# Performance work log

Measured on AMD Instinct MI355X. Metric: run time of the kernel, lower is better.

## Reference

```python
import jax, jax.numpy as jnp
from jax import lax

D_MODEL = 1024
BATCH = 8
SEQ = 2048
DEPTH = 2
DEC_BATCH = 128
DEC_SEQ = 4

D_LRU = D_MODEL // 2
LRU_BLOCKS = 8
LRU_BW = D_LRU // LRU_BLOCKS
CONV_W = 4
LRU_C = 8.0
D_RWKV = D_MODEL - D_LRU
RWKV_HEAD = 64
RWKV_HEADS = D_RWKV // RWKV_HEAD
R_DECAY = 64
R_ICLR = 64
R_GATE = 128
D_MIX = D_LRU + D_RWKV
RWKV_PROJ_W = 3 * D_RWKV + R_DECAY + R_ICLR + R_GATE
IN_W = 2 * D_LRU + RWKV_PROJ_W
D_FF = 256 * ((8 * D_MODEL // 3 + 255) // 256)
N_MOD = 9
NORM_EPS = 1e-6
GN_EPS = 64e-5
L2_EPS = 1e-12


def _rms(x, g):
    xf = x.astype(jnp.float32)
    y = xf * lax.rsqrt(jnp.mean(xf * xf, axis=-1, keepdims=True) + NORM_EPS)
    return (y * g.astype(jnp.float32)).astype(x.dtype)


def _modulate(h, shift, scale):
    return h * (1 + scale[:, None, :]) + shift[:, None, :]


def _swiglu(h, w_gate, w_up, w_down):
    return (jax.nn.silu(h @ w_gate) * (h @ w_up)) @ w_down


def _linear_scan(a, b, h0):
    b = b.at[:, 0].add(a[:, 0] * h0)

    def combine(left, right):
        a_l, b_l = left
        a_r, b_r = right
        return a_l * a_r, a_r * b_l + b_r

    _, h = lax.associative_scan(combine, (a, b), axis=1)
    return h


def _wkv7(S0, r, w, k, v, a, b):
    def step(S, inp):
        r_t, w_t, k_t, v_t, a_t, b_t = inp
        sa = jnp.einsum("bhvk,bhk->bhv", S, a_t)
        S = S * w_t[:, :, None, :] + sa[..., None] * b_t[:, :, None, :] + v_t[..., None] * k_t[:, :, None, :]
        return S, jnp.einsum("bhvk,bhk->bhv", S, r_t)

    xs = tuple(jnp.moveaxis(t, 1, 0) for t in (r, w, k, v, a, b))
    S, ys = lax.scan(step, S0, xs)
    return jnp.moveaxis(ys, 0, 1), S


def _rglru_group(xb, gb, conv_buf, h0, p):
    B, T, _ = xb.shape
    f32 = jnp.float32
    xpad = jnp.concatenate([conv_buf.astype(xb.dtype), xb], axis=1)
    cw = p["lru_conv_w"]
    xc = xpad[:, CONV_W - 1:] * cw[CONV_W - 1] + p["lru_conv_b"]
    for j in range(CONV_W - 1):
        xc = xc + xpad[:, j:j + T] * cw[j]
    xcb = xc.reshape(B, T, LRU_BLOCKS, LRU_BW)
    gate_x = jax.nn.sigmoid((jnp.einsum("btnc,ncd->btnd", xcb, p["lru_wx"]).reshape(B, T, D_LRU) + p["lru_bx"]).astype(f32))
    gate_a = jax.nn.sigmoid((jnp.einsum("btnc,ncd->btnd", xcb, p["lru_wa"]).reshape(B, T, D_LRU) + p["lru_ba"]).astype(f32))
    log_a = -LRU_C * gate_a * jax.nn.softplus(-p["lru_lambda"].astype(f32))
    a = jnp.exp(log_a)
    b = jnp.sqrt(-jnp.expm1(2.0 * log_a)) * gate_x * xc.astype(f32)
    h = _linear_scan(a, b, h0.astype(f32))
    y = (h * jax.nn.gelu(gb.astype(f32))).astype(xb.dtype)
    return y, xpad[:, T:], h[:, -1]


def _rwkv7_group(pr, shift_buf, S0, p):
    B, T, _ = pr.shape
    f32 = jnp.float32
    prev = jnp.concatenate([shift_buf[:, None, :].astype(pr.dtype), pr[:, :-1]], axis=1)
    xs = pr + (prev - pr) * p["rwkv_mu"]
    o1, o2, o3 = D_RWKV, 2 * D_RWKV, 3 * D_RWKV
    o4, o5 = o3 + R_DECAY, o3 + R_DECAY + R_ICLR
    r, k, v = xs[..., :o1], xs[..., o1:o2], xs[..., o2:o3]
    wd, ad, gd = xs[..., o3:o4], xs[..., o4:o5], xs[..., o5:]
    w_log = -jax.nn.softplus(-(p["rwkv_w0"] + jnp.tanh(wd) @ p["rwkv_w2"]).astype(f32)) - 0.5
    decay = jnp.exp(-jnp.exp(w_log))
    a_rate = jax.nn.sigmoid((p["rwkv_a0"] + ad @ p["rwkv_a2"]).astype(f32))
    g = (jax.nn.sigmoid(gd) @ p["rwkv_g2"]).astype(f32)

    def heads(t):
        return t.reshape(B, T, RWKV_HEADS, RWKV_HEAD)

    kf = k.astype(f32)
    kk = heads(kf * p["rwkv_k_k"])
    kk = kk / jnp.maximum(jnp.sqrt(jnp.sum(kk * kk, axis=-1, keepdims=True)), L2_EPS)
    kf = kf * (1.0 + (a_rate - 1.0) * p["rwkv_k_a"])
    rh, kh, vh = heads(r.astype(f32)), heads(kf), heads(v.astype(f32))
    y, S = _wkv7(S0.astype(f32), rh, heads(decay), kh, vh, -kk, kk * heads(a_rate))
    mu = jnp.mean(y, axis=-1, keepdims=True)
    var = jnp.mean(jnp.square(y - mu), axis=-1, keepdims=True)
    yn = ((y - mu) * lax.rsqrt(var + GN_EPS)).reshape(B, T, D_RWKV) * p["rwkv_ln_w"] + p["rwkv_ln_b"]
    bonus = jnp.sum(rh * kh * p["rwkv_r_k"], axis=-1, keepdims=True) * vh
    out = (yn + bonus.reshape(B, T, D_RWKV)) * g
    return out.astype(pr.dtype), pr[:, -1], S


def _mixer(h, conv_buf, h0, shift_buf, S0, p):
    proj = h @ p["w_in"]
    y_lru, n_conv, n_h = _rglru_group(proj[..., :D_LRU], proj[..., D_LRU:2 * D_LRU], conv_buf, h0, p)
    y_rw, n_shift, n_S = _rwkv7_group(proj[..., 2 * D_LRU:], shift_buf, S0, p)
    out = jnp.concatenate([y_lru, y_rw], axis=-1) @ p["w_out"]
    return out, (n_conv, n_h, n_shift, n_S)


def _trunk(x, c, conv, hst, shift, wkv, params, final_norm):
    cs = jax.nn.silu(c)
    outs = ([], [], [], [])
    for l in range(DEPTH):
        p = {name: arr[l] for name, arr in params.items()}
        mod = cs @ p["w_ada"] + p["b_ada"]
        sh1, sc1, g1, sh2, sc2, g2, sh3, sc3, g3 = jnp.split(mod, N_MOD, axis=-1)
        h = _modulate(_rms(x, p["ffn1_norm"]), sh1, sc1)
        x = x + 0.5 * g1[:, None, :] * _swiglu(h, p["ffn1_w_gate"], p["ffn1_w_up"], p["ffn1_w_down"])
        h = _modulate(_rms(x, p["mix_norm"]), sh2, sc2)
        m, new = _mixer(h, conv[l], hst[l], shift[l], wkv[l], p)
        x = x + g2[:, None, :] * m
        h = _modulate(_rms(x, p["ffn2_norm"]), sh3, sc3)
        x = x + 0.5 * g3[:, None, :] * _swiglu(h, p["ffn2_w_gate"], p["ffn2_w_up"], p["ffn2_w_down"])
        for lst, s in zip(outs, new):
            lst.append(s.astype(x.dtype))
    y = _rms(x, final_norm)
    return y, tuple(jnp.stack(lst) for lst in outs)


def setup_inputs(seed: int = 0) -> dict:
    key = jax.random.key(seed)
    ks = list(jax.random.split(key, 48))
    f32 = jnp.float32

    def nrm(i, shape, s):
        return s * jax.random.normal(ks[i], shape, f32)

    d = D_MODEL
    lam_u = jax.random.uniform(ks[40], (DEPTH, D_LRU), f32, 0.9, 0.999)
    lam_s = lam_u ** (1.0 / LRU_C)
    return {
        "x_prompt": nrm(0, (BATCH, SEQ, d), 1.0),
        "x_sample": nrm(1, (DEC_BATCH, DEC_SEQ, d), 1.0),
        "c_prompt": nrm(2, (BATCH, d), 1.0),
        "c_sample": nrm(3, (DEC_BATCH, d), 1.0),
        "state_lru_conv": nrm(4, (DEPTH, DEC_BATCH, CONV_W - 1, D_LRU), 1.0),
        "state_lru_h": nrm(5, (DEPTH, DEC_BATCH, D_LRU), 0.5),
        "state_rwkv_shift": nrm(6, (DEPTH, DEC_BATCH, RWKV_PROJ_W), 1.0),
        "state_rwkv_wkv": nrm(7, (DEPTH, DEC_BATCH, RWKV_HEADS, RWKV_HEAD, RWKV_HEAD), 0.3),
        "w_ada": nrm(8, (DEPTH, d, N_MOD * d), 0.5 * d ** -0.5),
        "b_ada": nrm(9, (DEPTH, N_MOD * d), 0.02),
        "ffn1_norm": 1.0 + nrm(10, (DEPTH, d), 0.05),
        "ffn1_w_gate": nrm(11, (DEPTH, d, D_FF), d ** -0.5),
        "ffn1_w_up": nrm(12, (DEPTH, d, D_FF), d ** -0.5),
        "ffn1_w_down": nrm(13, (DEPTH, D_FF, d), D_FF ** -0.5),
        "mix_norm": 1.0 + nrm(14, (DEPTH, d), 0.05),
        "w_in": nrm(15, (DEPTH, d, IN_W), d ** -0.5),
        "w_out": nrm(16, (DEPTH, D_MIX, d), D_MIX ** -0.5),
        "lru_conv_w": nrm(17, (DEPTH, CONV_W, D_LRU), CONV_W ** -0.5),
        "lru_conv_b": nrm(18, (DEPTH, D_LRU), 0.02),
        "lru_wx": nrm(19, (DEPTH, LRU_BLOCKS, LRU_BW, LRU_BW), LRU_BW ** -0.5),
        "lru_bx": nrm(20, (DEPTH, D_LRU), 0.02),
        "lru_wa": nrm(21, (DEPTH, LRU_BLOCKS, LRU_BW, LRU_BW), LRU_BW ** -0.5),
        "lru_ba": nrm(22, (DEPTH, D_LRU), 0.02),
        "lru_lambda": jnp.log(lam_s) - jnp.log1p(-lam_s),
        "rwkv_mu": jax.random.uniform(ks[23], (DEPTH, RWKV_PROJ_W), f32, 0.0, 1.0),
        "rwkv_w0": jax.random.uniform(ks[24], (DEPTH, D_RWKV), f32, -6.0, -1.0),
        "rwkv_w2": nrm(25, (DEPTH, R_DECAY, D_RWKV), 0.5 * R_DECAY ** -0.5),
        "rwkv_a0": nrm(26, (DEPTH, D_RWKV), 0.5),
        "rwkv_a2": nrm(27, (DEPTH, R_ICLR, D_RWKV), 0.5 * R_ICLR ** -0.5),
        "rwkv_g2": nrm(28, (DEPTH, R_GATE, D_RWKV), R_GATE ** -0.5),
        "rwkv_k_k": 0.85 + nrm(29, (DEPTH, D_RWKV), 0.05),
        "rwkv_k_a": 1.0 + nrm(30, (DEPTH, D_RWKV), 0.05),
        "rwkv_r_k": nrm(31, (DEPTH, RWKV_HEADS, RWKV_HEAD), 0.1),
        "rwkv_ln_w": 1.0 + nrm(32, (DEPTH, D_RWKV), 0.05),
        "rwkv_ln_b": nrm(33, (DEPTH, D_RWKV), 0.02),
        "ffn2_norm": 1.0 + nrm(34, (DEPTH, d), 0.05),
        "ffn2_w_gate": nrm(35, (DEPTH, d, D_FF), d ** -0.5),
        "ffn2_w_up": nrm(36, (DEPTH, d, D_FF), d ** -0.5),
        "ffn2_w_down": nrm(37, (DEPTH, D_FF, d), D_FF ** -0.5),
        "final_norm": 1.0 + nrm(38, (d,), 0.05),
    }

# ... rest of the reference not shown
```

## Files before the change

kernel.hip:

```cpp
#include <hip/hip_runtime.h>
#include <hip/hip_cooperative_groups.h>
#include <cstdio>
namespace cg = cooperative_groups;

#define LAS __attribute__((address_space(3)))
typedef unsigned short bf16_t;
typedef short bf16x8 __attribute__((ext_vector_type(8)));
typedef float f32x4 __attribute__((ext_vector_type(4)));
typedef float f32x2 __attribute__((ext_vector_type(2)));
typedef unsigned u32x4 __attribute__((ext_vector_type(4)));
typedef unsigned u32x2 __attribute__((ext_vector_type(2)));

constexpr int D = 1024, MTP = 16384, MTS = 512, MT = 16896, FF = 2816, INW = 2816, PW = 1792, NMR = 136;
constexpr int LDS_BYTES = 131072;
constexpr size_t SZ_WGU = (size_t)5632 * 1024 * 2, SZ_WD = (size_t)1024 * 2816 * 2, SZ_WIN = (size_t)2816 * 1024 * 2, SZ_WOUT = (size_t)1024 * 1024 * 2;
constexpr size_t WS_WGU1 = 4096, WS_WD1 = WS_WGU1 + SZ_WGU, WS_WIN = WS_WD1 + SZ_WD, WS_WOUT = WS_WIN + SZ_WIN, WS_WGU2 = WS_WOUT + SZ_WOUT, WS_WD2 = WS_WGU2 + SZ_WGU;
constexpr size_t WS_MOD = WS_WD2 + SZ_WD, SZ_MOD = (size_t)2 * NMR * 9216 * 4;
constexpr size_t WS_AADA = WS_MOD + SZ_MOD, SZ_AADA = (size_t)256 * 1024 * 2;
constexpr size_t WS_HB = WS_AADA + SZ_AADA, SZ_HB = (size_t)MT * 1024 * 2;
constexpr size_t WS_R1 = WS_HB + SZ_HB, SZ_R1 = (size_t)MT * 2816 * 2;
constexpr size_t WS_R2 = WS_R1 + SZ_R1, SZ_ARR = (size_t)MT * 512 * 2;
constexpr size_t WS_END = WS_R2 + 8 * SZ_ARR;
enum { A_LA = 0, A_GX, A_R, A_EW, A_KF, A_V, A_KK, A_BB };
constexpr size_t O_PCONV = (size_t)MT * 1024, O_PH = O_PCONV + 24576, O_PSHIFT = O_PH + 8192, O_PWKV = O_PSHIFT + 28672, O_SCONV = O_PWKV + 524288,
                 O_SH = O_SCONV + 393216, O_SSHIFT = O_SH + 131072, O_SWKV = O_SSHIFT + 458752;
enum { I_XP = 0, I_XS, I_CP, I_CS, I_SCONV, I_SH, I_SSHIFT, I_SWKV, I_WADA, I_BADA, I_F1N, I_F1G, I_F1U, I_F1D, I_MIXN, I_WIN, I_WOUT, I_CONVW, I_CONVB, I_LWX, I_LBX,
       I_LWA, I_LBA, I_LAM, I_MU, I_W0, I_W2, I_A0, I_A2, I_G2, I_KK, I_KA, I_RK, I_LNW, I_LNB, I_F2N, I_F2G, I_F2U, I_F2D, I_FN };

struct Params { const float* in[40]; float* out; unsigned char* ws; };
typedef const __attribute__((address_space(4))) Params* PP;
struct Ids { int wv, bid, nb; };
__device__ __forceinline__ int make_tid(int wv) { int lane_v; asm volatile("v_mbcnt_lo_u32_b32 %0, -1, 0\n\tv_mbcnt_hi_u32_b32 %0, -1, %0" : "=v"(lane_v)); return wv * 64 + lane_v; }
#define TID tid_local
#define BID (I.bid)
#define NB (I.nb)

__device__ __forceinline__ float bf2f(bf16_t h) { return __uint_as_float((unsigned)h << 16); }
__device__ __forceinline__ unsigned cvt_pk_bf16(float lo, float hi) { unsigned r; asm("v_cvt_pk_bf16_f32 %0, %1, %2" : "=v"(r) : "v"(lo), "v"(hi)); return r; }
__device__ __forceinline__ bf16_t f2bf(float f) { return (bf16_t)(cvt_pk_bf16(f, 0.f) & 0xffffu); }
__device__ __forceinline__ float rcpf(float x) { return __builtin_amdgcn_rcpf(x); }
__device__ __forceinline__ float sigmoidf(float x) { return rcpf(1.0f + __expf(-x)); }
__device__ __forceinline__ float tanh_f(float x) { return 1.0f - 2.0f * rcpf(1.0f + __expf(2.0f * x)); }
__device__ __forceinline__ float gelu_tanh(float x) { const float u = 0.7978845608f * (x + 0.044715f * x * x * x); return 0.5f * x * (1.0f + tanh_f(u)); }
__device__ __forceinline__ float softplusf(float x) { return fmaxf(x, 0.f) + log1pf(__expf(-fabsf(x))); }
template <int CTRL> __device__ __forceinline__ float dpp_mov(float x) {
    return __builtin_bit_cast(float, __builtin_amdgcn_update_dpp(0, __builtin_bit_cast(int, x), CTRL, 0xF, 0xF, true));
}
__device__ __forceinline__ float row16_allsum(float x) {
    x += dpp_mov<0xB1>(x); x += dpp_mov<0x4E>(x); x += dpp_mov<0x141>(x); x += dpp_mov<0x140>(x); return x;
}
__device__ __forceinline__ float wave_sum(float x) {
    x = row16_allsum(x);
    const float a = __builtin_bit_cast(float, __builtin_amdgcn_readlane(__builtin_bit_cast(int, x), 0)), b = __builtin_bit_cast(float, __builtin_amdgcn_readlane(__builtin_bit_cast(int, x), 16)),
                c = __builtin_bit_cast(float, __builtin_amdgcn_readlane(__builtin_bit_cast(int, x), 32)), d = __builtin_bit_cast(float, __builtin_amdgcn_readlane(__builtin_bit_cast(int, x), 48));
    return (a + b) + (c + d);
}
__device__ __forceinline__ int mod_row(int r) { return r < MTP ? (r >> 11) : 8 + ((r - MTP) >> 2); }
__device__ __forceinline__ int t_in_seq(int r) { return r < MTP ? (r & 2047) : ((r - MTP) & 3); }

namespace pg8 {
constexpr int BM = 256, BK = 64, HALF = 128, HTB = HALF * BK * 2, STAGE_BYTES = 8 * HTB, NXCD = 8, WGM = 8;
__device__ __forceinline__ int lds_byte(int r, int c) { const int st = (r >> 4) * 2 + (c >> 5), rr = r & 15, cc = c & 31, ob = rr * 64 + cc * 2; return st * 1024 + (ob ^ (((ob >> 9) & 1) << 5)); }
__device__ __forceinline__ void stage_rc(int b, int& R, int& C) { const int st = b / 1024, sb = b % 1024, swz = sb ^ (((sb >> 9) & 1) << 5); R = (st >> 1) * 16 + swz / 64; C = (st & 1) * 32 + (swz % 64) / 2; }
struct Unit { int pm, pn; };
struct Gemm { const bf16_t* A; const bf16_t* Bt; int M, N, K; };
struct StaticOrder {
    int nM, nN, nwg, G, c;
    __device__ void init(int M, int N, int G_, int c_) { nM = M / BM; nN = N / BM; nwg = nM * nN; G = G_; c = c_; }
    __device__ bool next(int i, Unit& u) const {
        const long L = (long)i * G + c; if (L >= nwg) return false;
        int wgid = (int)L; { const int q = nwg / NXCD, r = nwg % NXCD, xcd = wgid % NXCD, off = wgid / NXCD; wgid = (xcd < r ? xcd * (q + 1) : r * (q + 1) + (xcd - r) * q) + off; }
        const int nig = WGM * nN, gid = wgid / nig, fm = gid * WGM, gsz = (nM - fm) < WGM ? (nM - fm) : WGM;
        u.pm = fm + ((wgid % nig) % gsz); u.pn = (wgid % nig) / gsz; return true;
    }
};
template <class Epi>
__device__ __forceinline__ void gemm_phase(LAS unsigned char* lds, const Gemm g, const StaticOrder& S, const Epi& E, const Ids I) {
    const int tid_local = make_tid(I.wv);
    const int tid = TID, wid = __builtin_amdgcn_readfirstlane(tid >> 6), lane = tid & 63, wr = wid >> 2, wc = wid & 3, fr = lane & 15, fq = lane >> 4;
    const int K = g.K, nt = K / BK;
    unsigned voffA[2], voffB[2];
#pragma unroll
    for (int i = 0; i < 2; ++i) { int R, C; stage_rc(tid * 16 + i * 8192, R, C); voffA[i] = (unsigned)(R * K + C) * 2u; voffB[i] = (unsigned)(R * K + C) * 2u; }
    const size_t kstep = (size_t)(BK * 2);
    const size_t hstep = (size_t)HALF * K * 2;
    const size_t tstep = 2 * hstep;
    const unsigned ldsw = (unsigned)wid * 1024u;
    const int aoff = lds_byte(wr * 64 + fr, fq * 8), boff = lds_byte(wc * 32 + fr, fq * 8);
// ... 226 lines not shown
        LAS float* XC = (LAS float*)lds; LAS float* WX = XC + 64 * 68; LAS float* WA = WX + 4096;
        const int d = tid & 63, tg = tid >> 6;
        for (int u = BID; u < 264 * 8; u += NB) {
            const int tt = u >> 3, n = u & 7, r0 = tt * 64, chg = n * 64 + d;
            const float* wx = P->in[I_LWX] + ((size_t)l * 8 + n) * 4096; const float* wa = P->in[I_LWA] + ((size_t)l * 8 + n) * 4096;
#pragma unroll
            for (int i = 0; i < 8; ++i) { WX[tid + 512 * i] = wx[tid + 512 * i]; WA[tid + 512 * i] = wa[tid + 512 * i]; }
            const float* cw = P->in[I_CONVW] + (size_t)l * 4 * 512; const float cwv[4] = {cw[chg], cw[512 + chg], cw[1024 + chg], cw[1536 + chg]}; const float cb = P->in[I_CONVB][l * 512 + chg];
#pragma unroll
            for (int i = 0; i < 8; ++i) { const int r = r0 + tg * 8 + i, t = t_in_seq(r); float a = cb;
#pragma unroll
                for (int j = 0; j < 4; ++j) { const int ts = t - 3 + j; float xv;
                    if (ts >= 0) xv = bf2f(PR[(size_t)(r - 3 + j) * INW + chg]);
                    else xv = (r < MTP) ? 0.f : P->in[I_SCONV][(((size_t)l * 128 + ((r - MTP) >> 2)) * 3 + (ts + 3)) * 512 + chg];
                    a += xv * cwv[j]; }
                XC[d * 68 + tg * 8 + i] = a; }
            __syncthreads();
            float ax[8], aa[8];
#pragma unroll
            for (int i = 0; i < 8; ++i) { ax[i] = 0.f; aa[i] = 0.f; }
#pragma unroll 4
            for (int c = 0; c < 64; ++c) { const float wxv = WX[c * 64 + d], wav = WA[c * 64 + d];
                const f32x4 x0 = *(const LAS f32x4*)(XC + c * 68 + tg * 8), x1 = *(const LAS f32x4*)(XC + c * 68 + tg * 8 + 4);
#pragma unroll
                for (int i = 0; i < 4; ++i) { ax[i] += x0[i] * wxv; aa[i] += x0[i] * wav; ax[4 + i] += x1[i] * wxv; aa[4 + i] += x1[i] * wav; } }
            const float bx = P->in[I_LBX][l * 512 + chg], ba = P->in[I_LBA][l * 512 + chg], sp = softplusf(-P->in[I_LAM][l * 512 + chg]);
#pragma unroll
            for (int i = 0; i < 8; ++i) { const int r = r0 + tg * 8 + i; const float gxv = sigmoidf(ax[i] + bx), gav = sigmoidf(aa[i] + ba), la = -8.0f * gav * sp, xc = XC[d * 68 + tg * 8 + i];
                arr[A_LA * AS + (size_t)r * 512 + chg] = f2bf(la); arr[A_GX * AS + (size_t)r * 512 + chg] = f2bf(gxv * xc); }
            __syncthreads();
        }
    }
    {
        LAS float* TW = (LAS float*)lds; LAS float* AD = TW + 1024;
        const int d = tid; const float* mu = P->in[I_MU] + (size_t)l * PW;
        const float w0 = P->in[I_W0][l * 512 + d], a0 = P->in[I_A0][l * 512 + d], kkw = P->in[I_KK][l * 512 + d], kaw = P->in[I_KA][l * 512 + d];
        const float mur = mu[d], muk = mu[512 + d], muv = mu[1024 + d];
        const float* w2 = P->in[I_W2] + (size_t)l * 64 * 512 + d; const float* a2 = P->in[I_A2] + (size_t)l * 64 * 512 + d;
        for (int u = BID; u < MT / 16; u += NB) {
            const int r0 = u * 16;
#pragma unroll
            for (int i = 0; i < 4; ++i) { const int idx = tid + 512 * i, tok = idx >> 7, col = idx & 127, r = r0 + tok, t = t_in_seq(r);
                const float cur = bf2f(PR[(size_t)r * INW + 2560 + col]);
                const float prev = t > 0 ? bf2f(PR[(size_t)(r - 1) * INW + 2560 + col]) : (r < MTP ? 0.f : P->in[I_SSHIFT][((size_t)l * 128 + ((r - MTP) >> 2)) * PW + 1536 + col]);
                const float xs = cur + (prev - cur) * mu[1536 + col];
                if (col < 64) TW[col * 16 + tok] = tanh_f(xs); else AD[(col - 64) * 16 + tok] = xs; }
            __syncthreads();
            float aw[16], aa[16];
#pragma unroll
            for (int i = 0; i < 16; ++i) { aw[i] = 0.f; aa[i] = 0.f; }
#pragma unroll 2
            for (int c = 0; c < 64; ++c) { const float w2v = w2[c * 512], a2v = a2[c * 512];
#pragma unroll
                for (int q = 0; q < 4; ++q) { const f32x4 tw = *(const LAS f32x4*)(TW + c * 16 + q * 4), ad = *(const LAS f32x4*)(AD + c * 16 + q * 4);
#pragma unroll
                    for (int j = 0; j < 4; ++j) { aw[q * 4 + j] += tw[j] * w2v; aa[q * 4 + j] += ad[j] * a2v; } } }
#pragma unroll 4
            for (int i = 0; i < 16; ++i) { const int r = r0 + i, t = t_in_seq(r); const bf16_t* pc = PR + (size_t)r * INW + 1024 + d;
                const float cr = bf2f(pc[0]), ck = bf2f(pc[512]), cv = bf2f(pc[1024]); float pr_, pk_, pv_;
                if (t > 0) { pr_ = bf2f(pc[-INW]); pk_ = bf2f(pc[512 - INW]); pv_ = bf2f(pc[1024 - INW]); }
                else if (r < MTP) { pr_ = 0.f; pk_ = 0.f; pv_ = 0.f; }
                else { const float* sp = P->in[I_SSHIFT] + ((size_t)l * 128 + ((r - MTP) >> 2)) * PW + d; pr_ = sp[0]; pk_ = sp[512]; pv_ = sp[1024]; }
                const float xr = cr + (pr_ - cr) * mur, xk = ck + (pk_ - ck) * muk, xv = cv + (pv_ - cv) * muv;
                const float ew = 0.60653066f * sigmoidf(w0 + aw[i]);
                const float ar = sigmoidf(a0 + aa[i]);
                float kk = xk * kkw; const float ssq = wave_sum(kk * kk); kk = kk / fmaxf(sqrtf(ssq), 1e-12f);
                const float kf = xk * (1.0f + (ar - 1.0f) * kaw);
                const size_t o = (size_t)r * 512 + d;
                arr[A_R * AS + o] = f2bf(xr); arr[A_EW * AS + o] = f2bf(ew); arr[A_KF * AS + o] = f2bf(kf); arr[A_V * AS + o] = f2bf(xv); arr[A_KK * AS + o] = f2bf(kk); arr[A_BB * AS + o] = f2bf(kk * ar); }
            __syncthreads();
        }
    }
    for (int idx = BID * 512 + tid; idx < NMR * 3328; idx += NB * 512) {
        const int m = idx / 3328, e = idx - m * 3328;
        if (e < 1536) { const int j = e >> 9, ch = e & 511; const int row = (m < 8) ? m * 2048 + 2045 + j : MTP + (m - 8) * 4 + 1 + j; const float v = bf2f(PR[(size_t)row * INW + ch]);
            if (m < 8) P->out[O_PCONV + (((size_t)l * 8 + m) * 3 + j) * 512 + ch] = v; else P->out[O_SCONV + (((size_t)l * 128 + (m - 8)) * 3 + j) * 512 + ch] = v; }
        else { const int col = e - 1536; const int row = (m < 8) ? m * 2048 + 2047 : MTP + (m - 8) * 4 + 3; const float v = bf2f(PR[(size_t)row * INW + 1024 + col]);
            if (m < 8) P->out[O_PSHIFT + ((size_t)l * 8 + m) * PW + col] = v; else P->out[O_SSHIFT + ((size_t)l * 128 + (m - 8)) * PW + col] = v; }
    }
}

__device__ __forceinline__ void scan_lru(PP P, int l, LAS unsigned char* lds, const Ids I) {
    const int tid = make_tid(I.wv); unsigned char* ws = P->ws;
    const bf16_t* PR = (const bf16_t*)(ws + WS_R1); const bf16_t* LA = (const bf16_t*)(ws + WS_R2) + (size_t)A_LA * MT * 512; const bf16_t* GX = (const bf16_t*)(ws + WS_R2) + (size_t)A_GX * MT * 512;
    bf16_t* ymix = (bf16_t*)(ws + WS_HB); float* out = P->out;
    LAS f32x2* AB = (LAS f32x2*)lds;
    for (int u = BID; u < 256; u += NB) {
        const int b = u >> 5, ch = (u & 31) * 16 + (tid & 15), chunk = tid >> 4; const unsigned row0 = (unsigned)b * 2048u + (unsigned)chunk * 64u;
        float A = 1.f, B = 0.f;
#pragma unroll 4
        for (unsigned s = 0; s < 64; ++s) { const unsigned o = (row0 + s) * 512u + ch; const float la = bf2f(LA[o]), gx = bf2f(GX[o]); const float a = __expf(la), bb = sqrtf(fmaxf(1.f - a * a, 0.f)) * gx;
            B = a * B + bb; A *= a; }
        AB[chunk * 16 + (tid & 15)] = (f32x2){A, B};
        __syncthreads();
        float h = 0.f;
        for (int c = 0; c < chunk; ++c) { const f32x2 ab = AB[c * 16 + (tid & 15)]; h = ab.x * h + ab.y; }
#pragma unroll 4
        for (unsigned s = 0; s < 64; ++s) { const unsigned row = row0 + s, o = row * 512u + ch; const float la = bf2f(LA[o]), gx = bf2f(GX[o]); const float a = __expf(la), bb = sqrtf(fmaxf(1.f - a * a, 0.f)) * gx;
            h = a * h + bb; const float gb = bf2f(PR[row * (unsigned)INW + 512u + ch]); ymix[row * 1024u + ch] = f2bf(h * gelu_tanh(gb)); }
        if (chunk == 31) out[O_PH + (unsigned)(l * 8 + b) * 512u + ch] = h;
        __syncthreads();
    }
    for (int g = BID * 512 + tid; g < 128 * 512; g += NB * 512) {
        const int sb = g >> 9, ch = g & 511; float h = P->in[I_SH][(unsigned)(l * 128 + sb) * 512u + ch];
#pragma unroll
        for (unsigned s = 0; s < 4; ++s) { const unsigned row = (unsigned)MTP + sb * 4 + s, o = row * 512u + ch; const float la = bf2f(LA[o]), gx = bf2f(GX[o]); const float a = __expf(la), bb = sqrtf(fmaxf(1.f - a * a, 0.f)) * gx;
            h = a * h + bb; const float gb = bf2f(PR[row * (unsigned)INW + 512u + ch]); ymix[row * 1024u + ch] = f2bf(h * gelu_tanh(gb)); }
        out[O_SH + (unsigned)(l * 128 + sb) * 512u + ch] = h;
    }
}
__device__ __forceinline__ void unpack8(const u32x4 w, float (&f)[8]) {
#pragma unroll
    for (int i = 0; i < 4; ++i) { f[2 * i] = __uint_as_float(w[i] << 16); f[2 * i + 1] = __uint_as_float(w[i] & 0xffff0000u); }
}
__device__ __forceinline__ f32x4 unpack4(const u32x2 w) { return (f32x4){__uint_as_float(w[0] << 16), __uint_as_float(w[0] & 0xffff0000u), __uint_as_float(w[1] << 16), __uint_as_float(w[1] & 0xffff0000u)}; }
__device__ __forceinline__ void scan_wkv_sample(PP P, int l, const Ids I) {
    const int tid = make_tid(I.wv), wave = __builtin_amdgcn_readfirstlane(tid >> 6), lane = tid & 63, rowl = lane >> 4, kseg = lane & 15; unsigned char* ws = P->ws;
    const bf16_t* arr = (const bf16_t*)(ws + WS_R2); const unsigned AS = (unsigned)MT * 512u; bf16_t* ymix = (bf16_t*)(ws + WS_HB);
    const float* sin_ = P->in[I_SWKV]; float* out = P->out;
    const int gw = BID * 8 + wave, nw = NB * 8;
    for (int q = gw; q < 128 * 8 * 16; q += nw) {
        const int pair = q >> 4, rgp = q & 15, sb = pair >> 3, h = pair & 7, vrow = rgp * 4 + rowl;
        const unsigned so = ((unsigned)((l * 128 + sb) * 8 + h) * 64u + vrow) * 64u + kseg * 4;
        f32x4 S = *(const f32x4*)(sin_ + so);
        f32x4 r_[4], w_[4], k_[4], a_[4], b_[4]; float v_[4];
#pragma unroll
        for (int s = 0; s < 4; ++s) { const unsigned row = (unsigned)MTP + sb * 4 + s, o = row * 512u + h * 64 + kseg * 4;
            r_[s] = unpack4(*(const u32x2*)(arr + A_R * AS + o)); w_[s] = unpack4(*(const u32x2*)(arr + A_EW * AS + o)); k_[s] = unpack4(*(const u32x2*)(arr + A_KF * AS + o));
            a_[s] = unpack4(*(const u32x2*)(arr + A_KK * AS + o)); b_[s] = unpack4(*(const u32x2*)(arr + A_BB * AS + o)); v_[s] = bf2f(arr[A_V * AS + row * 512u + h * 64 + vrow]); }
#pragma unroll
        for (int s = 0; s < 4; ++s) { const unsigned row = (unsigned)MTP + sb * 4 + s;
            const float p = (S[0] * a_[s][0] + S[1] * a_[s][1]) + (S[2] * a_[s][2] + S[3] * a_[s][3]); const float sa = -row16_allsum(p);
#pragma unroll
            for (int j = 0; j < 4; ++j) S[j] = fmaf(S[j], __expf(-w_[s][j]), fmaf(sa, b_[s][j], v_[s] * k_[s][j]));
            const float y = row16_allsum((S[0] * r_[s][0] + S[1] * r_[s][1]) + (S[2] * r_[s][2] + S[3] * r_[s][3]));
            if (kseg == 0) ymix[row * 1024u + 512u + h * 64 + vrow] = f2bf(y); }
        *(f32x4*)(out + O_SWKV + so) = S;
    }
}
__device__ __forceinline__ void scan_wkv_prompt(PP P, int l, LAS unsigned char* lds, const Ids I) {
    const int tid = make_tid(I.wv), wave = __builtin_amdgcn_readfirstlane(tid >> 6), lane = tid & 63, rowl = lane >> 4, kseg = lane & 15; unsigned char* ws = P->ws;
    const bf16_t* arr = (const bf16_t*)(ws + WS_R2); const unsigned AS = (unsigned)MT * 512u; bf16_t* ymix = (bf16_t*)(ws + WS_HB); float* out = P->out;
    LAS float* buf = (LAS float*)lds;
    LAS float* ybuf = buf + 2 * 32 * 336;
    for (int u = BID; u < 256; u += NB) {
        const int bh = u >> 2, rg = u & 3, b = bh >> 3, h = bh & 7; const unsigned rowbase = (unsigned)b * 2048u;
// ... 30 lines not shown
                        S2 = fmaf(S2, w4[2], fmaf(sa, b4[2], vv * k4[2])); S3 = fmaf(S3, w4[3], fmaf(sa, b4[3], vv * k4[3]));
                        const float y = row16_allsum((S0 * r4[0] + S1 * r4[1]) + (S2 * r4[2] + S3 * r4[3]));
                        ykeep = (kseg == s) ? y : ykeep;
                        r4 = nr4; w4 = nw4; k4 = nk4; a4 = na4; b4 = nb4; vv = nvv;
                        asm volatile("" : "+v"(S0), "+v"(S1), "+v"(S2), "+v"(S3), "+v"(ykeep) :: "memory"); __builtin_amdgcn_sched_barrier(0);
                    }
                    yb[(half * 16 + kseg) * 16 + wave * 4 + rowl] = ykeep;
                }
            } else {
                if (c > 0) WKV_FLUSH(c - 1);
                if (c + 1 < 64) WKV_LOAD(c + 1);
            }
        }
        __syncthreads();
        if (wave >= 4) WKV_FLUSH(63);
        else { const int vrow = rg * 16 + wave * 4 + rowl; *(f32x4*)(out + O_PWKV + ((unsigned)((l * 8 + b) * 8 + h) * 64u + vrow) * 64u + kseg * 4) = (f32x4){S0, S1, S2, S3}; }
        __syncthreads();
#undef WKV_LOAD
#undef WKV_FLUSH
    }
}
__device__ __forceinline__ void phase_scan(PP P, int l, LAS unsigned char* lds, const Ids I) {
    scan_lru(P, l, lds, I);
    scan_wkv_sample(P, l, I);
    scan_wkv_prompt(P, l, lds, I);
}

__device__ __forceinline__ void phase_m2(PP P, int l, LAS unsigned char* lds, const Ids I) {
    const int tid_local = make_tid(I.wv);
    const int tid = TID, d = tid; unsigned char* ws = P->ws;
    const bf16_t* PR = (const bf16_t*)(ws + WS_R1); const bf16_t* arr = (const bf16_t*)(ws + WS_R2); const size_t AS = (size_t)MT * 512;
    bf16_t* ymix = (bf16_t*)(ws + WS_HB);
    LAS float* SG = (LAS float*)lds;
    const float* mu = P->in[I_MU] + (size_t)l * PW; const float* g2 = P->in[I_G2] + (size_t)l * 128 * 512 + d;
    const float lnw = P->in[I_LNW][l * 512 + d], lnb = P->in[I_LNB][l * 512 + d], rk = P->in[I_RK][l * 512 + d];
    for (int u = BID; u < MT / 16; u += NB) {
        const int r0 = u * 16;
#pragma unroll
        for (int i = 0; i < 4; ++i) { const int idx = tid + 512 * i, tok = idx >> 7, col = idx & 127, r = r0 + tok, t = t_in_seq(r);
            const float cur = bf2f(PR[(size_t)r * INW + 2688 + col]);
            const float prev = t > 0 ? bf2f(PR[(size_t)(r - 1) * INW + 2688 + col]) : (r < MTP ? 0.f : P->in[I_SSHIFT][((size_t)l * 128 + ((r - MTP) >> 2)) * PW + 1664 + col]);
            SG[col * 16 + tok] = sigmoidf(cur + (prev - cur) * mu[1664 + col]); }
        __syncthreads();
        float ag[16];
#pragma unroll
        for (int i = 0; i < 16; ++i) ag[i] = 0.f;
#pragma unroll 2
        for (int c = 0; c < 128; ++c) { const float gv = g2[c * 512];
#pragma unroll
            for (int q = 0; q < 4; ++q) { const f32x4 sg = *(const LAS f32x4*)(SG + c * 16 + q * 4);
#pragma unroll
                for (int j = 0; j < 4; ++j) ag[q * 4 + j] += sg[j] * gv; } }
#pragma unroll 4
        for (int i = 0; i < 16; ++i) { const size_t r = (size_t)r0 + i; const float y = bf2f(ymix[r * 1024 + 512 + d]);
            const float m = wave_sum(y) * (1.0f / 64.0f), dy = y - m, var = wave_sum(dy * dy) * (1.0f / 64.0f);
            const float yn = dy * rsqrtf(var + 64e-5f) * lnw + lnb;
            const float rr = bf2f(arr[A_R * AS + r * 512 + d]), kf = bf2f(arr[A_KF * AS + r * 512 + d]), vv = bf2f(arr[A_V * AS + r * 512 + d]);
            const float bs = wave_sum(rr * kf * rk);
            ymix[r * 1024 + 512 + d] = f2bf((yn + bs * vv) * ag[i]); }
        __syncthreads();
    }
}

__global__ void __launch_bounds__(512) mega(Params Pval) {
    extern __shared__ __attribute__((aligned(16))) unsigned char lds_raw[];
    LAS unsigned char* lds = (LAS unsigned char*)lds_raw;
    cg::grid_group grid = cg::this_grid();
    const int NSTEP = 2 + 2 * 12 + 1;
    const int wave_s = __builtin_amdgcn_readfirstlane((int)threadIdx.x >> 6);
#pragma unroll 1
    for (int step = 0; step < NSTEP; ++step) {
        Ids I; I.bid = (int)blockIdx.x; I.nb = (int)gridDim.x; int wv = wave_s;
        unsigned long long pv = (unsigned long long)__builtin_amdgcn_kernarg_segment_ptr();
        asm volatile("" : "+s"(wv), "+s"(I.bid), "+s"(I.nb), "+s"(pv));
        I.bid = __builtin_amdgcn_readfirstlane(I.bid); I.nb = __builtin_amdgcn_readfirstlane(I.nb);
        I.wv = __builtin_amdgcn_readfirstlane(wv);
        PP P = (PP)(((unsigned long long)(unsigned)__builtin_amdgcn_readfirstlane((int)(pv >> 32)) << 32) | (unsigned long long)(unsigned)__builtin_amdgcn_readfirstlane((int)pv));
        unsigned char* ws = P->ws;
        if (step == 0) phase_prologue(P, lds, I);
        else if (step == 1) { EpiAda E{(float*)(ws + WS_MOD), P->in[I_BADA]}; run_gemm(lds, (const bf16_t*)(ws + WS_AADA), (const bf16_t*)(ws + WS_R2), 256, 2 * 9216, 1024, E, I); }
        else if (step == NSTEP - 1) phase_norm(P, 0, 3, I);
        else {
            const int l = (step - 2) / 12, sub = (step - 2) % 12;
            const float* modl = (const float*)(ws + WS_MOD) + (size_t)l * NMR * 9216;
            if (sub == 0 || sub == 3 || sub == 9) {
                if (sub == 0 && l == 1) convert_layer(P, 1, lds, I);
                phase_norm(P, l, sub == 0 ? 0 : (sub == 3 ? 1 : 2), I);
            } else if (sub == 1 || sub == 10) {
                EpiSwiGLU E{(bf16_t*)(ws + WS_R1)}; run_gemm(lds, (const bf16_t*)(ws + WS_HB), (const bf16_t*)(ws + (sub == 1 ? WS_WGU1 : WS_WGU2)), MT, 2 * FF, 1024, E, I);
            } else if (sub == 2 || sub == 8 || sub == 11) {
                const int gk = sub == 2 ? 2 : (sub == 8 ? 5 : 8);
                EpiResid E{P->out, modl + gk * 1024, sub == 8 ? 1.0f : 0.5f};
                const bf16_t* A = (const bf16_t*)(ws + (sub == 8 ? WS_HB : WS_R1)); const bf16_t* Bt = (const bf16_t*)(ws + (sub == 2 ? WS_WD1 : (sub == 8 ? WS_WOUT : WS_WD2)));
                run_gemm(lds, A, Bt, MT, 1024, sub == 8 ? 1024 : FF, E, I);
            } else if (sub == 4) {
                EpiProj E{(bf16_t*)(ws + WS_R1)}; run_gemm(lds, (const bf16_t*)(ws + WS_HB), (const bf16_t*)(ws + WS_WIN), MT, INW, 1024, E, I);
            } else if (sub == 5) phase_m1(P, l, lds, I);
            else if (sub == 6) phase_scan(P, l, lds, I);
            else phase_m2(P, l, lds, I);
        }
        if (step != NSTEP - 1) grid.sync();
    }
}

extern "C" void kernel_launch(void* const* d_in, const int* in_sizes, int n_in, void* d_out, int out_size, void* d_ws, size_t ws_size, hipStream_t stream) {
    static int grid_blocks = 0;
    if (!grid_blocks) {
        if (n_in != 40 || ws_size < WS_END) { fprintf(stderr, "kernel_launch: need 40 inputs and %zu bytes of workspace; got %d, %zu\n", (size_t)WS_END, n_in, ws_size); grid_blocks = -1; return; }
        int dev = 0, cus = 0, per_cu = 0;
        hipGetDevice(&dev);
        hipDeviceGetAttribute(&cus, hipDeviceAttributeMultiprocessorCount, dev);
        hipFuncSetAttribute((const void*)mega, hipFuncAttributeMaxDynamicSharedMemorySize, LDS_BYTES);
        hipOccupancyMaxActiveBlocksPerMultiprocessor(&per_cu, (const void*)mega, 512, LDS_BYTES);
        if (per_cu < 1) { fprintf(stderr, "kernel_launch: occupancy query says %d blocks per CU\n", per_cu); grid_blocks = -1; return; }
        grid_blocks = cus;
    }
    if (grid_blocks < 0) return;
    Params p{};
    for (int i = 0; i < 40; ++i) p.in[i] = (const float*)d_in[i];
    p.out = (float*)d_out; p.ws = (unsigned char*)d_ws;
    void* args[] = {&p};
    hipError_t e = hipLaunchCooperativeKernel((const void*)mega, dim3(grid_blocks), dim3(512), args, LDS_BYTES, stream);
    if (e != hipSuccess) fprintf(stderr, "cooperative launch failed: %s (grid %d)\n", hipGetErrorString(e), grid_blocks);
}
```

Baseline: 3.994 ms.

## Replace grid.sync with hierarchical XCD-aware barrier and restructure RWKV mix phases

Replaces the cooperative-groups grid sync after every step except the first with a custom two-level barrier: blocks first count in per-XCD counters, then one leader per XCD joins a top-level counter. The barrier words are zeroed with a memset before each launch. The RWKV mix phases are also reworked to process 8 tokens per tile, keep the w2/a2/g2 low-rank weights in registers, stage the shifted and mixed inputs in LDS with vectorized bf16 loads, and use split accumulators. A PROBE macro adds optional step repetition for timing experiments and is off by default. The register caching raises register pressure, and the spin barrier with a timeout could stall or lose ordering guarantees if a block misbehaves.

```diff
diff --git a/kernel.hip b/kernel.hip
--- a/kernel.hip
+++ b/kernel.hip
@@ -12,9 +12,12 @@
 typedef unsigned u32x2 __attribute__((ext_vector_type(2)));
 
 constexpr int D = 1024, MTP = 16384, MTS = 512, MT = 16896, FF = 2816, INW = 2816, PW = 1792, NMR = 136;
-constexpr int LDS_BYTES = 131072;
+#ifndef PROBE
+#define PROBE 0
+#endif
+constexpr int LDS_MAIN = 131072, LDS_BYTES = LDS_MAIN + 16;
 constexpr size_t SZ_WGU = (size_t)5632 * 1024 * 2, SZ_WD = (size_t)1024 * 2816 * 2, SZ_WIN = (size_t)2816 * 1024 * 2, SZ_WOUT = (size_t)1024 * 1024 * 2;
-constexpr size_t WS_WGU1 = 4096, WS_WD1 = WS_WGU1 + SZ_WGU, WS_WIN = WS_WD1 + SZ_WD, WS_WOUT = WS_WIN + SZ_WIN, WS_WGU2 = WS_WOUT + SZ_WOUT, WS_WD2 = WS_WGU2 + SZ_WGU;
+constexpr size_t WS_WGU1 = 16384, WS_WD1 = WS_WGU1 + SZ_WGU, WS_WIN = WS_WD1 + SZ_WD, WS_WOUT = WS_WIN + SZ_WIN, WS_WGU2 = WS_WOUT + SZ_WOUT, WS_WD2 = WS_WGU2 + SZ_WGU;
 constexpr size_t WS_MOD = WS_WD2 + SZ_WD, SZ_MOD = (size_t)2 * NMR * 9216 * 4;
 constexpr size_t WS_AADA = WS_MOD + SZ_MOD, SZ_AADA = (size_t)256 * 1024 * 2;
 constexpr size_t WS_HB = WS_AADA + SZ_AADA, SZ_HB = (size_t)MT * 1024 * 2;
@@ -54,6 +57,10 @@
     const float a = __builtin_bit_cast(float, __builtin_amdgcn_readlane(__builtin_bit_cast(int, x), 0)), b = __builtin_bit_cast(float, __builtin_amdgcn_readlane(__builtin_bit_cast(int, x), 16)),
                 c = __builtin_bit_cast(float, __builtin_amdgcn_readlane(__builtin_bit_cast(int, x), 32)), d = __builtin_bit_cast(float, __builtin_amdgcn_readlane(__builtin_bit_cast(int, x), 48));
     return (a + b) + (c + d);
+}
+__device__ __forceinline__ void unpack8(const u32x4 w, float (&f)[8]) {
+#pragma unroll
+    for (int i = 0; i < 4; ++i) { f[2 * i] = __uint_as_float(w[i] << 16); f[2 * i + 1] = __uint_as_float(w[i] & 0xffff0000u); }
 }
 __device__ __forceinline__ int mod_row(int r) { return r < MTP ? (r >> 11) : 8 + ((r - MTP) >> 2); }
 __device__ __forceinline__ int t_in_seq(int r) { return r < MTP ? (r & 2047) : ((r - MTP) & 3); }
@@ -346,38 +353,44 @@
         }
     }
     {
-        LAS float* TW = (LAS float*)lds; LAS float* AD = TW + 1024;
+        LAS float* XS = (LAS float*)lds;
         const int d = tid; const float* mu = P->in[I_MU] + (size_t)l * PW;
         const float w0 = P->in[I_W0][l * 512 + d], a0 = P->in[I_A0][l * 512 + d], kkw = P->in[I_KK][l * 512 + d], kaw = P->in[I_KA][l * 512 + d];
-        const float mur = mu[d], muk = mu[512 + d], muv = mu[1024 + d];
-        const float* w2 = P->in[I_W2] + (size_t)l * 64 * 512 + d; const float* a2 = P->in[I_A2] + (size_t)l * 64 * 512 + d;
-        for (int u = BID; u < MT / 16; u += NB) {
-            const int r0 = u * 16;
-#pragma unroll
-            for (int i = 0; i < 4; ++i) { const int idx = tid + 512 * i, tok = idx >> 7, col = idx & 127, r = r0 + tok, t = t_in_seq(r);
-                const float cur = bf2f(PR[(size_t)r * INW + 2560 + col]);
-                const float prev = t > 0 ? bf2f(PR[(size_t)(r - 1) * INW + 2560 + col]) : (r < MTP ? 0.f : P->in[I_SSHIFT][((size_t)l * 128 + ((r - MTP) >> 2)) * PW + 1536 + col]);
-                const float xs = cur + (prev - cur) * mu[1536 + col];
-                if (col < 64) TW[col * 16 + tok] = tanh_f(xs); else AD[(col - 64) * 16 + tok] = xs; }
+        float w2c[64], a2c[64];
+        { const float* w2 = P->in[I_W2] + (size_t)l * 64 * 512 + d; const float* a2 = P->in[I_A2] + (size_t)l * 64 * 512 + d;
+#pragma unroll
+          for (int c = 0; c < 64; ++c) { w2c[c] = w2[c * 512]; a2c[c] = a2[c * 512]; } }
+        for (int u = BID; u < MT / 8; u += NB) {
+            const int r0 = u * 8;
+#pragma unroll
+            for (int it = 0; it < 4; ++it) { const int e = tid + 512 * it;
+                if (e < 8 * 224) { const int tok = e / 224, col = (e - tok * 224) * 8, r = r0 + tok, t = t_in_seq(r);
+                    float cf[8], pf[8]; unpack8(*(const u32x4*)(PR + (size_t)r * INW + 1024 + col), cf);
+                    if (t > 0) unpack8(*(const u32x4*)(PR + (size_t)(r - 1) * INW + 1024 + col), pf);
+                    else if (r < MTP) {
+#pragma unroll
+                        for (int j = 0; j < 8; ++j) pf[j] = 0.f; }
+                    else { const float* sp = P->in[I_SSHIFT] + ((size_t)l * 128 + ((r - MTP) >> 2)) * PW + col; const f32x4 s0 = *(const f32x4*)sp, s1 = *(const f32x4*)(sp + 4);
+#pragma unroll
+                        for (int j = 0; j < 4; ++j) { pf[j] = s0[j]; pf[4 + j] = s1[j]; } }
+                    const f32x4 m0 = *(const f32x4*)(mu + col), m1 = *(const f32x4*)(mu + col + 4); float xs[8];
+#pragma unroll
+                    for (int j = 0; j < 4; ++j) { xs[j] = cf[j] + (pf[j] - cf[j]) * m0[j]; xs[4 + j] = cf[4 + j] + (pf[4 + j] - cf[4 + j]) * m1[j]; }
+                    if (col >= 1536 && col < 1600) {
+#pragma unroll
+                        for (int j = 0; j < 8; ++j) xs[j] = tanh_f(xs[j]); }
+                    *(LAS f32x4*)(XS + tok * 1792 + col) = (f32x4){xs[0], xs[1], xs[2], xs[3]}; *(LAS f32x4*)(XS + tok * 1792 + col + 4) = (f32x4){xs[4], xs[5], xs[6], xs[7]}; } }
             __syncthreads();
-            float aw[16], aa[16];
-#pragma unroll
-            for (int i = 0; i < 16; ++i) { aw[i] = 0.f; aa[i] = 0.f; }
-#pragma unroll 2
-            for (int c = 0; c < 64; ++c) { const float w2v = w2[c * 512], a2v = a2[c * 512];
-#pragma unroll
-                for (int q = 0; q < 4; ++q) { const f32x4 tw = *(const LAS f32x4*)(TW + c * 16 + q * 4), ad = *(const LAS f32x4*)(AD + c * 16 + q * 4);
-#pragma unroll
-                    for (int j = 0; j < 4; ++j) { aw[q * 4 + j] += tw[j] * w2v; aa[q * 4 + j] += ad[j] * a2v; } } }
-#pragma unroll 4
-            for (int i = 0; i < 16; ++i) { const int r = r0 + i, t = t_in_seq(r); const bf16_t* pc = PR + (size_t)r * INW + 1024 + d;
-                const float cr = bf2f(pc[0]), ck = bf2f(pc[512]), cv = bf2f(pc[1024]); float pr_, pk_, pv_;
-                if (t > 0) { pr_ = bf2f(pc[-INW]); pk_ = bf2f(pc[512 - INW]); pv_ = bf2f(pc[1024 - INW]); }
-                else if (r < MTP) { pr_ = 0.f; pk_ = 0.f; pv_ = 0.f; }
-                else { const float* sp = P->in[I_SSHIFT] + ((size_t)l * 128 + ((r - MTP) >> 2)) * PW + d; pr_ = sp[0]; pk_ = sp[512]; pv_ = sp[1024]; }
-                const float xr = cr + (pr_ - cr) * mur, xk = ck + (pk_ - ck) * muk, xv = cv + (pv_ - cv) * muv;
-                const float ew = 0.60653066f * sigmoidf(w0 + aw[i]);
-                const float ar = sigmoidf(a0 + aa[i]);
+#pragma unroll 1
+            for (int i = 0; i < 8; ++i) { const int r = r0 + i; const LAS float* xp = XS + i * 1792;
+                float aw0 = 0.f, aw1 = 0.f, aa0 = 0.f, aa1 = 0.f;
+#pragma unroll
+                for (int q = 0; q < 16; ++q) { const f32x4 tw = *(const LAS f32x4*)(xp + 1536 + q * 4), ad = *(const LAS f32x4*)(xp + 1600 + q * 4);
+                    aw0 += tw[0] * w2c[q * 4 + 0]; aw1 += tw[1] * w2c[q * 4 + 1]; aw0 += tw[2] * w2c[q * 4 + 2]; aw1 += tw[3] * w2c[q * 4 + 3];
+                    aa0 += ad[0] * a2c[q * 4 + 0]; aa1 += ad[1] * a2c[q * 4 + 1]; aa0 += ad[2] * a2c[q * 4 + 2]; aa1 += ad[3] * a2c[q * 4 + 3]; }
+                const float xr = xp[d], xk = xp[512 + d], xv = xp[1024 + d];
+                const float ew = 0.60653066f * sigmoidf(w0 + (aw0 + aw1));
+                const float ar = sigmoidf(a0 + (aa0 + aa1));
                 float kk = xk * kkw; const float ssq = wave_sum(kk * kk); kk = kk / fmaxf(sqrtf(ssq), 1e-12f);
                 const float kf = xk * (1.0f + (ar - 1.0f) * kaw);
                 const size_t o = (size_t)r * 512 + d;
@@ -422,10 +435,6 @@
             h = a * h + bb; const float gb = bf2f(PR[row * (unsigned)INW + 512u + ch]); ymix[row * 1024u + ch] = f2bf(h * gelu_tanh(gb)); }
         out[O_SH + (unsigned)(l * 128 + sb) * 512u + ch] = h;
     }
-}
-__device__ __forceinline__ void unpack8(const u32x4 w, float (&f)[8]) {
-#pragma unroll
-    for (int i = 0; i < 4; ++i) { f[2 * i] = __uint_as_float(w[i] << 16); f[2 * i + 1] = __uint_as_float(w[i] & 0xffff0000u); }
 }
 __device__ __forceinline__ f32x4 unpack4(const u32x2 w) { return (f32x4){__uint_as_float(w[0] << 16), __uint_as_float(w[0] & 0xffff0000u), __uint_as_float(w[1] << 16), __uint_as_float(w[1] & 0xffff0000u)}; }
 __device__ __forceinline__ void scan_wkv_sample(PP P, int l, const Ids I) {
@@ -522,34 +531,92 @@
     const bf16_t* PR = (const bf16_t*)(ws + WS_R1); const bf16_t* arr = (const bf16_t*)(ws + WS_R2); const size_t AS = (size_t)MT * 512;
     bf16_t* ymix = (bf16_t*)(ws + WS_HB);
     LAS float* SG = (LAS float*)lds;
-    const float* mu = P->in[I_MU] + (size_t)l * PW; const float* g2 = P->in[I_G2] + (size_t)l * 128 * 512 + d;
+    LAS float* LY = SG + 1024; LAS float* LR = LY + 4096; LAS float* LK = LR + 4096; LAS float* LV = LK + 4096;
+    const float* mu = P->in[I_MU] + (size_t)l * PW;
     const float lnw = P->in[I_LNW][l * 512 + d], lnb = P->in[I_LNB][l * 512 + d], rk = P->in[I_RK][l * 512 + d];
-    for (int u = BID; u < MT / 16; u += NB) {
-        const int r0 = u * 16;
-#pragma unroll
-        for (int i = 0; i < 4; ++i) { const int idx = tid + 512 * i, tok = idx >> 7, col = idx & 127, r = r0 + tok, t = t_in_seq(r);
+    float g2c[128];
+    { const float* g2 = P->in[I_G2] + (size_t)l * 128 * 512 + d;
+#pragma unroll
+      for (int c = 0; c < 128; ++c) g2c[c] = g2[c * 512]; }
+    for (int u = BID; u < MT / 8; u += NB) {
+        const int r0 = u * 8;
+#pragma unroll
+        for (int i = 0; i < 2; ++i) { const int idx = tid + 512 * i, tok = idx >> 7, col = idx & 127, r = r0 + tok, t = t_in_seq(r);
             const float cur = bf2f(PR[(size_t)r * INW + 2688 + col]);
             const float prev = t > 0 ? bf2f(PR[(size_t)(r - 1) * INW + 2688 + col]) : (r < MTP ? 0.f : P->in[I_SSHIFT][((size_t)l * 128 + ((r - MTP) >> 2)) * PW + 1664 + col]);
-            SG[col * 16 + tok] = sigmoidf(cur + (prev - cur) * mu[1664 + col]); }
+            SG[tok * 128 + col] = sigmoidf(cur + (prev - cur) * mu[1664 + col]); }
+        { const int tok = tid >> 6, c8 = (tid & 63) * 8; const size_t r = (size_t)r0 + tok; float f[8];
+            unpack8(*(const u32x4*)(ymix + r * 1024 + 512 + c8), f); *(LAS f32x4*)(LY + tok * 512 + c8) = (f32x4){f[0], f[1], f[2], f[3]}; *(LAS f32x4*)(LY + tok * 512 + c8 + 4) = (f32x4){f[4], f[5], f[6], f[7]};
+            unpack8(*(const u32x4*)(arr + A_R * AS + r * 512 + c8), f); *(LAS f32x4*)(LR + tok * 512 + c8) = (f32x4){f[0], f[1], f[2], f[3]}; *(LAS f32x4*)(LR + tok * 512 + c8 + 4) = (f32x4){f[4], f[5], f[6], f[7]};
+            unpack8(*(const u32x4*)(arr + A_KF * AS + r * 512 + c8), f); *(LAS f32x4*)(LK + tok * 512 + c8) = (f32x4){f[0], f[1], f[2], f[3]}; *(LAS f32x4*)(LK + tok * 512 + c8 + 4) = (f32x4){f[4], f[5], f[6], f[7]};
+            unpack8(*(const u32x4*)(arr + A_V * AS + r * 512 + c8), f); *(LAS f32x4*)(LV + tok * 512 + c8) = (f32x4){f[0], f[1], f[2], f[3]}; *(LAS f32x4*)(LV + tok * 512 + c8 + 4) = (f32x4){f[4], f[5], f[6], f[7]}; }
         __syncthreads();
-        float ag[16];
-#pragma unroll
-        for (int i = 0; i < 16; ++i) ag[i] = 0.f;
-#pragma unroll 2
-        for (int c = 0; c < 128; ++c) { const float gv = g2[c * 512];
-#pragma unroll
-            for (int q = 0; q < 4; ++q) { const f32x4 sg = *(const LAS f32x4*)(SG + c * 16 + q * 4);
-#pragma unroll
-                for (int j = 0; j < 4; ++j) ag[q * 4 + j] += sg[j] * gv; } }
-#pragma unroll 4
-        for (int i = 0; i < 16; ++i) { const size_t r = (size_t)r0 + i; const float y = bf2f(ymix[r * 1024 + 512 + d]);
+#pragma unroll 1
+        for (int i = 0; i < 8; ++i) { const size_t r = (size_t)r0 + i; const float y = LY[i * 512 + d], rr = LR[i * 512 + d], kf = LK[i * 512 + d], vv = LV[i * 512 + d];
+            float g0 = 0.f, g1 = 0.f, g2_ = 0.f, g3 = 0.f;
+#pragma unroll
+            for (int q = 0; q < 32; ++q) { const f32x4 sg = *(const LAS f32x4*)(SG + i * 128 + q * 4);
+                g0 += sg[0] * g2c[q * 4 + 0]; g1 += sg[1] * g2c[q * 4 + 1]; g2_ += sg[2] * g2c[q * 4 + 2]; g3 += sg[3] * g2c[q * 4 + 3]; }
             const float m = wave_sum(y) * (1.0f / 64.0f), dy = y - m, var = wave_sum(dy * dy) * (1.0f / 64.0f);
             const float yn = dy * rsqrtf(var + 64e-5f) * lnw + lnb;
-            const float rr = bf2f(arr[A_R * AS + r * 512 + d]), kf = bf2f(arr[A_KF * AS + r * 512 + d]), vv = bf2f(arr[A_V * AS + r * 512 + d]);
             const float bs = wave_sum(rr * kf * rk);
-            ymix[r * 1024 + 512 + d] = f2bf((yn + bs * vv) * ag[i]); }
+            ymix[r * 1024 + 512 + d] = f2bf((yn + bs * vv) * ((g0 + g1) + (g2_ + g3))); }
         __syncthreads();
     }
+}
+
+#define XB_TMO      128
+#define XB_XCNT(j)  (256  + 64 * (j))
+#define XB_XSUB(j)  (1280 + 64 * (j))
+#define XB_XGEN(j)  (2304 + 64 * (j))
+#define XB_TOP      3328
+#define XB_TOPGEN   3392
+#define XCD_BAR_WORDS 3456
+#define XB_SPIN_CAP (1u << 18)
+__device__ __forceinline__ unsigned xb_ld(unsigned* p)              { return __hip_atomic_load(p, __ATOMIC_RELAXED, __HIP_MEMORY_SCOPE_AGENT); }
+__device__ __forceinline__ unsigned xb_add(unsigned* p, unsigned v) { return __hip_atomic_fetch_add(p, v, __ATOMIC_RELAXED, __HIP_MEMORY_SCOPE_AGENT); }
+__device__ __forceinline__ unsigned xb_xcc_id() { return (unsigned)__builtin_amdgcn_s_getreg((3 << 11) | 20) & 0xFu; }
+#define XB_SPIN(cond, bar) do { unsigned _sp = 0; while (cond) { __builtin_amdgcn_s_sleep(1); \
+    if ((++_sp & 255u) == 0u) { if (xb_ld(&(bar)[XB_TMO])) break; if (_sp > XB_SPIN_CAP) { atomicAdd(&(bar)[XB_TMO], 1u); break; } } } } while (0)
+__device__ __forceinline__ void xcd_barrier_complete(unsigned* bar, unsigned x, unsigned G, unsigned& nloc, unsigned& nx) {
+    unsigned sum, cnt, mine, sp = 0u;
+    for (;;) {
+        sum = 0u; cnt = 0u; mine = 0u;
+#pragma unroll
+        for (unsigned j = 0; j < 16; ++j) { const unsigned c = xb_ld(&bar[XB_XCNT(j)]); sum += c; cnt += (c > 0u) ? 1u : 0u; mine = (j == x) ? c : mine; }
+        if (sum == G) break;
+        __builtin_amdgcn_s_sleep(1);
+        if ((++sp & 255u) == 0u) { if (xb_ld(&bar[XB_TMO])) break; if (sp > XB_SPIN_CAP) { atomicAdd(&bar[XB_TMO], 1u); break; } }
+    }
+    nloc = mine > 0u ? mine : 1u; nx = cnt > 0u ? cnt : 1u;
+}
+__device__ __forceinline__ void xcd_barrier(unsigned* bar, volatile LAS unsigned* st, const Ids I) {
+    asm volatile("s_waitcnt vmcnt(0)" ::: "memory");
+    __syncthreads();
+    if (make_tid(I.wv) == 0) {
+        const unsigned x = xb_xcc_id();
+        __builtin_amdgcn_s_waitcnt(0);
+        unsigned nloc = st[0], nx = st[1];
+        if (nloc == 0u) { xcd_barrier_complete(bar, x, (unsigned)I.nb, nloc, nx); st[0] = nloc; st[1] = nx; }
+        const unsigned old = xb_add(&bar[XB_XSUB(x)], 1u);
+        const unsigned gen = old / nloc;
+        if (old + 1u == (gen + 1u) * nloc) {
+            __builtin_amdgcn_fence(__ATOMIC_RELEASE, "agent");
+            asm volatile("s_waitcnt vmcnt(0)" ::: "memory");
+            const unsigned og = xb_add(&bar[XB_TOP], 1u);
+            const unsigned tg = og / nx;
+            if (og + 1u == (tg + 1u) * nx) xb_add(&bar[XB_TOPGEN], 1u);
+            else XB_SPIN(xb_ld(&bar[XB_TOPGEN]) == tg, bar);
+            __builtin_amdgcn_fence(__ATOMIC_ACQUIRE, "agent");
+            xb_add(&bar[XB_XGEN(x)], 1u);
+            asm volatile("s_waitcnt vmcnt(0)" ::: "memory");
+        } else {
+            XB_SPIN(xb_ld(&bar[XB_XGEN(x)]) == gen, bar);
+            __builtin_amdgcn_fence(__ATOMIC_ACQUIRE, "agent");
+            asm volatile("s_waitcnt vmcnt(0)" ::: "memory");
+        }
+    }
+    __syncthreads();
 }
 
 __global__ void __launch_bounds__(512) mega(Params Pval) {
@@ -558,6 +625,11 @@
     cg::grid_group grid = cg::this_grid();
     const int NSTEP = 2 + 2 * 12 + 1;
     const int wave_s = __builtin_amdgcn_readfirstlane((int)threadIdx.x >> 6);
+    {
+        volatile LAS unsigned* st0 = (volatile LAS unsigned*)(lds + LDS_MAIN);
+        if (threadIdx.x == 0) { st0[0] = 0u; st0[1] = 0u; (void)xb_add(&((unsigned*)Pval.ws)[XB_XCNT(xb_xcc_id())], 1u); }
+        __syncthreads();
+    }
 #pragma unroll 1
     for (int step = 0; step < NSTEP; ++step) {
         Ids I; I.bid = (int)blockIdx.x; I.nb = (int)gridDim.x; int wv = wave_s;
@@ -567,11 +639,30 @@
         I.wv = __builtin_amdgcn_readfirstlane(wv);
         PP P = (PP)(((unsigned long long)(unsigned)__builtin_amdgcn_readfirstlane((int)(pv >> 32)) << 32) | (unsigned long long)(unsigned)__builtin_amdgcn_readfirstlane((int)pv));
         unsigned char* ws = P->ws;
+        const bool mid = (step >= 2 && step < NSTEP - 1);
+        const int l = mid ? (step - 2) / 12 : 0, sub = mid ? (step - 2) % 12 : -1;
+        int nrep = 1;
+#if PROBE == 1
+        if (step == 1 || sub == 1 || sub == 4 || sub == 10) nrep = 2;
+#elif PROBE == 2
+        if (sub == 6) nrep = 2;
+#elif PROBE == 3
+        if (step == 0 || sub == 0 || sub == 3 || sub == 9 || sub == 5) nrep = 2;
+#elif PROBE == 4
+        if (step == 0) nrep = 2;
+#elif PROBE == 5
+        if (sub == 5) nrep = 2;
+#elif PROBE == 6
+        if (sub == 3 || sub == 9) nrep = 2;
+#elif PROBE == 7
+        if (step == 1) { for (int e = 0; e < 20; ++e) xcd_barrier((unsigned*)ws, (volatile LAS unsigned*)(lds + LDS_MAIN), I); }
+#endif
+#pragma unroll 1
+        for (int rep = 0; rep < nrep; ++rep) {
         if (step == 0) phase_prologue(P, lds, I);
         else if (step == 1) { EpiAda E{(float*)(ws + WS_MOD), P->in[I_BADA]}; run_gemm(lds, (const bf16_t*)(ws + WS_AADA), (const bf16_t*)(ws + WS_R2), 256, 2 * 9216, 1024, E, I); }
         else if (step == NSTEP - 1) phase_norm(P, 0, 3, I);
         else {
-            const int l = (step - 2) / 12, sub = (step - 2) % 12;
             const float* modl = (const float*)(ws + WS_MOD) + (size_t)l * NMR * 9216;
             if (sub == 0 || sub == 3 || sub == 9) {
                 if (sub == 0 && l == 1) convert_layer(P, 1, lds, I);
@@ -589,7 +680,9 @@
             else if (sub == 6) phase_scan(P, l, lds, I);
             else phase_m2(P, l, lds, I);
         }
-        if (step != NSTEP - 1) grid.sync();
+        if (step == 0) grid.sync();
+        else if (step != NSTEP - 1) xcd_barrier((unsigned*)ws, (volatile LAS unsigned*)(lds + LDS_MAIN), I);
+        }
     }
 }
 
@@ -609,6 +702,7 @@
     Params p{};
     for (int i = 0; i < 40; ++i) p.in[i] = (const float*)d_in[i];
     p.out = (float*)d_out; p.ws = (unsigned char*)d_ws;
+    if (hipMemsetAsync(d_ws, 0, 16384, stream) != hipSuccess) { fprintf(stderr, "kernel_launch: memset of the barrier words failed\n"); return; }
     void* args[] = {&p};
     hipError_t e = hipLaunchCooperativeKernel((const void*)mega, dim3(grid_blocks), dim3(512), args, LDS_BYTES, stream);
     if (e != hipSuccess) fprintf(stderr, "cooperative launch failed: %s (grid %d)\n", hipGetErrorString(e), grid_blocks);
```

Result: faster. 3.459 ms (-13.4%).
